# Kernel tuning notes

Measured on AMD Instinct MI355X. Metric: run time of the kernel, lower is better.

## Reference

```python
import math
import jax, jax.numpy as jnp
from jax import lax
import numpy as np

D_MODEL = 2048
BATCH = 32
SEQ = 256
DEPTH = 4
DEC_BATCH = 4
DEC_SEQ = 2048
PAST_LEN = 256

GRID_W = 64
WIN_R = 8
WIN_C = 16
N_HEADS_A = 16
HEAD_DIM_A = 64
W_A = N_HEADS_A * HEAD_DIM_A
Q_BLOCK = 128
N_HEADS_R = 16
HEAD_DIM_R = 64
W_R = N_HEADS_R * HEAD_DIM_R
LORA_W = 64
LORA_A = 64
LORA_G = 128
GN_EPS = 64e-5
W_C = 1024
POS_BANDS = 16
POS_EMB = 1 + 2 * POS_BANDS
FILTER_HIDDEN = 64
HY_TARGET = 1e-2
HY_FAST = 0.3
HY_SLOW = 1.5
D_FF = 4 * D_MODEL
N_MOD = 6
N_IN = 3 * W_A + 3 * W_R + 3 * W_C + 3 * D_MODEL
NORM_EPS = 1e-6
NEG_INF = -1e30


def rms_norm(x, g):
    xf = x.astype(jnp.float32)
    y = xf * lax.rsqrt(jnp.mean(xf * xf, -1, keepdims=True) + NORM_EPS)
    return (y * g.astype(jnp.float32)).astype(x.dtype)


def ada_modulation(cvec, w_mod, b_mod):
    m = jax.nn.silu(cvec) @ w_mod + b_mod
    return jnp.split(m[:, None, :], N_MOD, axis=-1)


def short_conv3(x, w, b):
    xp = jnp.pad(x, ((0, 0), (1, 1), (0, 0)))
    return xp[:, :-2] * w[0] + xp[:, 1:-1] * w[1] + xp[:, 2:] * w[2] + b


def attn_context(q, k, v):
    B, S, H, dh = q.shape
    nb = S // Q_BLOCK
    qb = jnp.moveaxis(q.reshape(B, nb, Q_BLOCK, H, dh), 1, 0)
    scale = HEAD_DIM_A ** -0.5

    def block(qi):
        s = jnp.einsum('bqhd,bkhd->bhqk', qi, k).astype(jnp.float32) * scale
        p = jax.nn.softmax(s, axis=-1).astype(v.dtype)
        return jnp.einsum('bhqk,bkhd->bqhd', p, v)

    o = lax.map(block, qb)
    return jnp.moveaxis(o, 0, 1).reshape(B, S, H * dh)


def na_indices(rows):
    wr = min(WIN_R, rows)
    r = np.arange(rows)
    r0 = np.clip(r - wr // 2, 0, rows - wr)
    key_rows = r0[:, None] + np.arange(wr)[None, :]
    dr = key_rows - r[:, None] + (WIN_R - 1)
    cq = np.arange(GRID_W)
    c0 = np.clip(cq - WIN_C // 2, 0, GRID_W - WIN_C)
    ck = np.arange(GRID_W)
    col_ok = (ck[None, :] >= c0[:, None]) & (ck[None, :] < c0[:, None] + WIN_C)
    dc = np.clip(ck[None, :] - cq[:, None], -(WIN_C - 1), WIN_C - 1) + (WIN_C - 1)
    mask = np.broadcast_to(col_ok[:, None, :], (GRID_W, wr, GRID_W)).reshape(GRID_W, wr * GRID_W)
    return wr, key_rows, dr, dc, mask


def attn_latent(q, k, v, k_ctx, v_ctx, rpb):
    B, L, H, dh = q.shape
    rows = L // GRID_W
    wr, key_rows, dr, dc, mask = na_indices(rows)
    nl = wr * GRID_W
    qg = q.reshape(B, rows, GRID_W, H, dh)
    kg = k.reshape(B, rows, GRID_W, H, dh)[:, key_rows].reshape(B, rows, nl, H, dh)
    vg = v.reshape(B, rows, GRID_W, H, dh)[:, key_rows].reshape(B, rows, nl, H, dh)
    scale = HEAD_DIM_A ** -0.5
    s_loc = jnp.einsum('brqhd,brkhd->bhrqk', qg, kg).astype(jnp.float32) * scale
    bias = rpb[:, dr[:, None, :, None], dc[None, :, None, :]]
    bias = bias.reshape(H, rows, GRID_W, nl).astype(jnp.float32)
    s_loc = jnp.where(mask, s_loc + bias[None], NEG_INF)
    s_ctx = jnp.einsum('brqhd,bkhd->bhrqk', qg, k_ctx).astype(jnp.float32) * scale
    p = jax.nn.softmax(jnp.concatenate([s_loc, s_ctx], -1), axis=-1).astype(v.dtype)
    o = (jnp.einsum('bhrqk,brkhd->brqhd', p[..., :nl], vg)
         + jnp.einsum('bhrqk,bkhd->brqhd', p[..., nl:], v_ctx))
    return o.reshape(B, L, H * dh)


def wkv_step(S, inp):
    r_t, w_t, k_t, v_t, kk_t, b_t = inp
    sa = jnp.einsum('behvk,behk->behv', S, -kk_t)
    S = S * w_t[..., None, :] + sa[..., None] * b_t[..., None, :] + v_t[..., None] * k_t[..., None, :]
    y = jnp.einsum('behvk,behk->behv', S, r_t)
    return S, y


def rwkv_branch(h, rkv, S0, lp):
    B, L, _ = h.shape
    f32 = jnp.float32
    heads = lambda t: t.reshape(t.shape[:-1] + (N_HEADS_R, HEAD_DIM_R))
    rkv = short_conv3(rkv, lp['wkv_conv_w'], lp['wkv_conv_b']).astype(f32)
    r, k, v = [heads(t) for t in jnp.split(rkv, 3, -1)]
    kk = k * heads(lp['wkv_k_k'].astype(f32))
    kk = kk * lax.rsqrt(jnp.sum(kk * kk, -1, keepdims=True) + 1e-12)
    lw = jnp.tanh(jnp.einsum('bld,edr->bler', h, lp['wkv_w1']).astype(f32))
    w_log = lp['wkv_w0'].astype(f32) + jnp.einsum('bler,erc->blec', lw, lp['wkv_w2'].astype(f32))
    decay = heads(jnp.exp(-jnp.exp(-jax.nn.softplus(-w_log) - 0.5)))
    la = jnp.einsum('bld,edr->bler', h, lp['wkv_a1']).astype(f32)
    a = heads(jax.nn.sigmoid(lp['wkv_a0'].astype(f32)
                             + jnp.einsum('bler,erc->blec', la, lp['wkv_a2'].astype(f32))))
    k_dir = k[:, :, None] * (1.0 + (a - 1.0) * heads(lp['wkv_k_a'].astype(f32)))
    kk_dir = jnp.broadcast_to(kk[:, :, None], a.shape)
    r_dir = jnp.broadcast_to(r[:, :, None], a.shape)
    v_dir = jnp.broadcast_to(v[:, :, None], a.shape)

    def orient(t):
        return jnp.stack([t[:, :, 0], jnp.flip(t[:, :, 1], 1)], 2)

    xs = tuple(jnp.moveaxis(orient(t), 1, 0)
               for t in (r_dir, decay, k_dir, v_dir, kk_dir, kk_dir * a))
    S_fin, ys = lax.scan(wkv_step, S0.astype(f32), xs)
    ys = jnp.moveaxis(ys, 0, 1)
    y = ys[:, :, 0] + jnp.flip(ys[:, :, 1], 1)
    mu = jnp.mean(y, -1, keepdims=True)
    var = jnp.mean(jnp.square(y - mu), -1, keepdims=True)
    yn = ((y - mu) * lax.rsqrt(var + GN_EPS)).reshape(B, L, W_R)
    yn = yn * lp['wkv_gn_g'].astype(f32) + lp['wkv_gn_b'].astype(f32)
    bonus = (jnp.sum(r * k * lp['wkv_r_k'].astype(f32), -1, keepdims=True) * v).reshape(B, L, W_R)
    g = (jax.nn.sigmoid(h @ lp['wkv_g1']) @ lp['wkv_g2']).astype(f32)
    return ((yn + bonus) * g).astype(h.dtype), S_fin


def hyena_pos_features(L):
    t = np.linspace(0.0, 1.0, L, dtype=np.float32)[:, None]
    w = 2.0 * np.pi * np.arange(L, dtype=np.float32)[:, None] / L
    f = np.linspace(1e-4, POS_BANDS - 1, POS_BANDS, dtype=np.float32)[None, :]
    z = np.concatenate([t, np.cos(f * w), -np.sin(f * w)], -1).astype(np.float32)
    dist = (np.abs(np.arange(L) - L // 2).astype(np.float32) / L)[:, None]
    deltas = np.abs(np.linspace(math.log(HY_TARGET) / HY_SLOW, math.log(HY_TARGET) / HY_FAST,
                                W_C, dtype=np.float32))[None, :]
    window = np.exp(-dist * deltas).astype(np.float32)
    return z, window


def hyena_branch(u, lp):
    B, L, _ = u.shape
    f32 = jnp.float32
    u = short_conv3(u, lp['hy_conv_w'], lp['hy_conv_b'])
    x0, x1, vv = jnp.split(u, 3, -1)
    z_pos, window = hyena_pos_features(L)
    freq = lp['hy_freq'].astype(f32)
    t = jnp.sin(freq * (z_pos @ lp['hy_f1'].astype(f32) + lp['hy_fb1'].astype(f32)))
    t = jnp.sin(freq * (t @ lp['hy_f2'].astype(f32) + lp['hy_fb2'].astype(f32)))
    filt = (t @ lp['hy_f3'].astype(f32)) * window
    filt = filt / (jnp.sum(jnp.abs(filt), 0, keepdims=True) + 1e-6)
    z = (vv * x1).astype(f32)
    n = 2 * L
    y = jnp.fft.irfft(jnp.fft.rfft(z, n=n, axis=1) * jnp.fft.rfft(filt, n=n, axis=0)[None],
                      n=n, axis=1)[:, L // 2: L // 2 + L]
    y = y + z * lp['hy_d'].astype(f32)
    return (x0.astype(f32) * y).astype(u.dtype)


def trunk_layer(x, cvec, lp, ctx_k=None, ctx_v=None, S0=None):
    B, L, _ = x.shape
    sh1, sc1, ga1, sh2, sc2, ga2 = ada_modulation(cvec, lp['w_mod'], lp['b_mod'])
    h = rms_norm(x, lp['ln1']) * (1.0 + sc1) + sh1
    proj = h @ lp['w_in']
    s1 = 3 * W_A
    s2 = s1 + 3 * W_R
    s3 = s2 + 3 * W_C
    qkv, rkv, hyu, gl = jnp.split(proj, [s1, s2, s3], -1)
    q, k, v = [t.reshape(B, L, N_HEADS_A, HEAD_DIM_A) for t in jnp.split(qkv, 3, -1)]
    if ctx_k is None:
        o_a = attn_context(q, k, v)
        S0 = jnp.zeros((B, 2, N_HEADS_R, HEAD_DIM_R, HEAD_DIM_R), jnp.float32)
    else:
        o_a = attn_latent(q, k, v, ctx_k, ctx_v, lp['rpb'])
    o_r, S_fin = rwkv_branch(h, rkv, S0, lp)
    o_c = hyena_branch(hyu, lp)
    g_a, g_r, g_c = jnp.split(jax.nn.sigmoid(gl), 3, -1)
    merged = g_a * (o_a @ lp['w_pa']) + g_r * (o_r @ lp['w_pr']) + g_c * (o_c @ lp['w_pc'])
    x = x + ga1 * (merged @ lp['w_out'])
    h2 = rms_norm(x, lp['ln2']) * (1.0 + sc2) + sh2
    f = jnp.square(jax.nn.relu(h2 @ lp['w_ff1'] + lp['b_ff1'])) @ lp['w_ff2'] + lp['b_ff2']
    x = x + ga2 * f
    return x, k, v, S_fin.astype(x.dtype)


def setup_inputs(seed: int = 0) -> dict:
    key = jax.random.key(seed)
    keys = iter(jax.random.split(key, 96))

    def nrm(shape, scale):
        return scale * jax.random.normal(next(keys), shape, jnp.float32)

    D = D_MODEL
    inp = {}
    inp['x_prompt'] = nrm((BATCH, SEQ, D), 1.0)
    inp['x_sample'] = nrm((DEC_BATCH, DEC_SEQ, D), 1.0)
    inp['cache_k'] = nrm((DEC_BATCH, DEPTH, PAST_LEN, N_HEADS_A, HEAD_DIM_A), 1.0)
    inp['cache_v'] = nrm((DEC_BATCH, DEPTH, PAST_LEN, N_HEADS_A, HEAD_DIM_A), 1.0)
    inp['state_wkv'] = nrm((DEC_BATCH, DEPTH, 2, N_HEADS_R, HEAD_DIM_R, HEAD_DIM_R), 0.5)
    inp['c'] = nrm((DEC_BATCH, D), 1.0)
    inp['c_ctx'] = nrm((D,), 1.0)
    inp['ln1_g'] = 1.0 + nrm((DEPTH, D), 0.01)
    inp['ln2_g'] = 1.0 + nrm((DEPTH, D), 0.01)
    inp['w_mod'] = nrm((DEPTH, D, N_MOD * D), 0.5 * D ** -0.5)
    inp['b_mod'] = nrm((DEPTH, N_MOD * D), 0.01)
    inp['w_in'] = nrm((DEPTH, D, N_IN), D ** -0.5)
    inp['rpb'] = nrm((DEPTH, N_HEADS_A, 2 * WIN_R - 1, 2 * WIN_C - 1), 0.1)
    inp['wkv_conv_w'] = nrm((DEPTH, 3, 3 * W_R), 0.5)
    inp['wkv_conv_b'] = nrm((DEPTH, 3 * W_R), 0.01)
    inp['wkv_w0'] = -1.0 + nrm((DEPTH, 2, W_R), 0.5)
    inp['wkv_w1'] = nrm((DEPTH, 2, D, LORA_W), D ** -0.5)
# ... rest of the reference not shown
```

## Files before the change

### kernel.hip

```cpp
#include <hip/hip_runtime.h>
#include <cstdio>
#include <cstdint>

#ifndef MK_MULTI
#define MK_MULTI 0
#endif

#define GAS __attribute__((address_space(1)))
#define LAS __attribute__((address_space(3)))
typedef unsigned short bf16;
typedef short bf16x8 __attribute__((ext_vector_type(8)));
typedef short s16x4 __attribute__((ext_vector_type(4)));
typedef float f32x4 __attribute__((ext_vector_type(4)));
typedef float f32x2 __attribute__((ext_vector_type(2)));
typedef float f32x16 __attribute__((ext_vector_type(16)));
typedef unsigned u32x4 __attribute__((ext_vector_type(4)));
typedef unsigned u32x2 __attribute__((ext_vector_type(2)));
typedef __bf16 bf16x2_t __attribute__((ext_vector_type(2)));

constexpr int D = 2048, DEPTH = 4, NPR = 8192  , M = 16384, DFF = 8192;
constexpr int NPROJ = 15872;
constexpr int COL_K = 1024, COL_V = 2048, COL_R = 3072, COL_X0 = 6144, COL_X1 = 7168, COL_VV = 8192, COL_GL = 9216, COL_LW = 15360, COL_G1A = 15488;
constexpr int L_P = 256, L_S = 2048;

// ... 117 lines not shown
}

struct Args { const float* in[N_INPUTS]; float* out; unsigned char* ws; int ph_lo, ph_hi; };
struct Frame {
    LAS unsigned char* lds;
    int tid, lane, wave, G, bid;
};
constexpr int LDS_ARGT = 131072 + 1024;
__device__ __forceinline__ const float* INP(const Frame& F, int k) {
    const LAS unsigned* t = (const LAS unsigned*)(F.lds + LDS_ARGT) + 2 * k;
    const unsigned lo = __builtin_amdgcn_readfirstlane(t[0]), hi = __builtin_amdgcn_readfirstlane(t[1]);
    return (const float*)(((unsigned long long)hi << 32) | lo);
}
__device__ __forceinline__ float* OUTP(const Frame& F) { return (float*)INP(F, 46); }
__device__ __forceinline__ unsigned char* WSP(const Frame& F) { return (unsigned char*)INP(F, 47); }

namespace pg8 {
constexpr int BM = 256, BK = 64, HALF = 128, HTB = HALF * BK * 2, STAGE_BYTES = 8 * HTB, NXCD = 8, WGM = 8;
__host__ __device__ __forceinline__ int lds_byte(int r, int c) { const int st = (r >> 4) * 2 + (c >> 5), rr = r & 15, cc = c & 31, ob = rr * 64 + cc * 2; return st * 1024 + (ob ^ (((ob >> 9) & 1) << 5)); }
__host__ __device__ __forceinline__ void stage_rc(int b, int& R, int& C) { const int st = b / 1024, sb = b % 1024, swz = sb ^ (((sb >> 9) & 1) << 5); R = (st >> 1) * 16 + swz / 64; C = (st & 1) * 32 + (swz % 64) / 2; }
__host__ __device__ __forceinline__ int perm32(int rho) { const int n = rho >> 4, i = rho & 15; return 8 * (i >> 2) + 4 * n + (i & 3); }

struct Unit { int pm, pn, br; };
struct Gemm { const bf16* A; const bf16* Bt; int lda, ldb, K; int a_br_stride  , a_br4_off  , b_br_tiles  ; };

struct Order {
    int nM, nN, nwg, G, c, nbr;
    __device__ void init(int Mrows, int N, int G_, int c_, int nbr_) { nM = Mrows / BM; nN = N / BM; nwg = nM * nN; G = G_; c = c_; nbr = nbr_; }
    __device__ bool next(int i, Unit& u) const {
        const int it = i / nbr; u.br = i - it * nbr;
        const long L = (long)it * G + c; if (L >= nwg) return false;
        int wgid = (int)L; { const int q = nwg / NXCD, r = nwg % NXCD, xcd = wgid % NXCD, off = wgid / NXCD; wgid = (xcd < r ? xcd * (q + 1) : r * (q + 1) + (xcd - r) * q) + off; }
        const int nig = WGM * nN, gid = wgid / nig, fm = gid * WGM, gsz = (nM - fm) < WGM ? (nM - fm) : WGM;
        u.pm = fm + ((wgid % nig) % gsz); u.pn = (wgid % nig) / gsz; return true;
    }
};
struct Order5 {
    Order o;
    __device__ void init(int Mrows, int G_, int c_) { o.init(Mrows, 20 * BM, G_, c_, 1); }
    __device__ bool next(int i, Unit& u) const { if (!o.next(i, u)) return false; u.br = u.pn >> 2; u.pn &= 3; return true; }
};

template <class Epi, class Sched>
__device__ __forceinline__ void gemm_phase(LAS unsigned char* lds, const Gemm g, const Sched& S, const Epi& E, int wave) {
    int tid = wave * 64 + lane_id(); asm volatile("" : "+v"(tid));
    const int wid = __builtin_amdgcn_readfirstlane(tid >> 6), lane = tid & 63, wr = wid >> 2, wc = wid & 3, fr = lane & 15, fq = lane >> 4;
    const int K = g.K, nt = K / BK;
    unsigned voffA[2], voffB[2];
#pragma unroll
    for (int i = 0; i < 2; ++i) { int R, C; stage_rc(tid * 16 + i * 8192, R, C); const int Rb = Epi::PERM ? ((R & ~31) + perm32(R & 31)) : R;
        voffA[i] = (unsigned)(R * g.lda + C) * 2u; voffB[i] = (unsigned)(Rb * g.ldb + C) * 2u; }
    const size_t kstep = (size_t)(BK * 2);
    const size_t hstepA = (size_t)HALF * g.lda * 2, hstepB = (size_t)HALF * g.ldb * 2;
    const unsigned ldsw = (unsigned)wid * 1024u;
    const int aoff = lds_byte(wr * 64 + fr, fq * 8), boff = lds_byte(wc * 32 + fr, fq * 8);
#define PG8_APTR(u) ((const char*)g.A + ((size_t)(u).pm * 256 * g.lda + (size_t)(u).br * g.a_br_stride + ((u).br == 4 ? g.a_br4_off : 0)) * 2)
#define PG8_BPTR(u) ((const char*)g.Bt + ((size_t)((u).br * g.b_br_tiles + (u).pn) * 256 * g.ldb) * 2)
#define PG8_SA(b, h) (((b) * 2 + (h)) * HTB)
#define PG8_SB(b, h) ((4 + (b) * 2 + (h)) * HTB)
#define PG8_STAGE(bufoff, gbase, voff) do { _Pragma("unroll") for (int _i = 0; _i < 2; ++_i) \
        __builtin_amdgcn_global_load_lds((const unsigned*)((const char*)(gbase) + (voff)[_i]), (LAS unsigned*)(lds + (bufoff) + ldsw + _i * 8192), 16, 0, 0); } while (0)
#define PG8_LDA(dst, b, h) do { _Pragma("unroll") for (int m = 0; m < 4; ++m) _Pragma("unroll") for (int k = 0; k < 2; ++k) dst[m][k] = *(const LAS bf16x8*)(lds + PG8_SA(b, h) + aoff + m * 2048 + k * 1024); } while (0)
#define PG8_LDB(dst, b, h) do { _Pragma("unroll") for (int n = 0; n < 2; ++n) _Pragma("unroll") for (int k = 0; k < 2; ++k) dst[n][k] = *(const LAS bf16x8*)(lds + PG8_SB(b, h) + boff + n * 2048 + k * 1024); } while (0)
#define PG8_MMA(ai, bj, At, Bt) do { __builtin_amdgcn_s_setprio(1); _Pragma("unroll") for (int m = 0; m < 4; ++m) _Pragma("unroll") for (int n = 0; n < 2; ++n) _Pragma("unroll") for (int k = 0; k < 2; ++k) \
        acc[ai][bj][m][n] = __builtin_amdgcn_mfma_f32_16x16x32_bf16(Bt[n][k], At[m][k], acc[ai][bj][m][n], 0, 0, 0); __builtin_amdgcn_s_setprio(0); } while (0)
#define PG8_WAIT_V(n) asm volatile("s_waitcnt vmcnt(" #n ")" ::: "memory")
#define PG8_WAIT_L(n) asm volatile("s_waitcnt lgkmcnt(" #n ")" ::: "memory")
#define PG8_BAR __builtin_amdgcn_s_barrier()
#define PG8_SCHED __builtin_amdgcn_sched_barrier(0)
    Unit cur, nxt; int ui = 0;
    if (!S.next(0, cur)) return;
    f32x4 acc[2][2][4][2];
#pragma unroll
    for (int a = 0; a < 2; ++a)
#pragma unroll
        for (int b = 0; b < 2; ++b)
#pragma unroll
            for (int m = 0; m < 4; ++m)
#pragma unroll
// ... 73 lines not shown
#pragma unroll
                for (int bj = 0; bj < 2; ++bj) {
                    f32x4 v0 = acc[ai][bj][m][0], v1 = acc[ai][bj][m][1];
                    if (mode == 1) { if (colb + bj * HALF < COL_G1A) {
#pragma unroll
                        for (int j = 0; j < 4; ++j) { v0[j] = tanhf(v0[j]); v1[j] = tanhf(v1[j]); } } }
                    else if (mode == 3) {
#pragma unroll
                        for (int j = 0; j < 4; ++j) { v0[j] = sigmoidf_(v0[j]); v1[j] = sigmoidf_(v1[j]); } }
                    else if (mode == 2) { const bool act = (colb + bj * HALF) < 15744;
#pragma unroll
                        for (int j = 0; j < 4; ++j) { v0[j] = act ? sigmoidf_(v0[j]) : 0.f; v1[j] = act ? sigmoidf_(v1[j]) : 0.f; } }
                    u32x4 w; w.x = cvtpk(v0[0], v0[1]); w.y = cvtpk(v0[2], v0[3]); w.z = cvtpk(v1[0], v1[1]); w.w = cvtpk(v1[2], v1[3]);
                    *(u32x4*)(rowp + bj * HALF) = w;
                    if (kv) { const int col = colb + bj * HALF; float* ob = (u.pn < 8) ? outk : outv; const int ch = col - ((u.pn < 8) ? COL_K : COL_V);
                        float* dst = ob + ((size_t)(((row >> 8) * 4 + layer) * 256 + (row & 255))) * 1024 + ch;
                        *(f32x4*)dst = v0; *(f32x4*)(dst + 4) = v1; }
                }
            }
    }
};
struct EpiLora2 {
    static constexpr bool PERM = true;
    float* dec; bf16* abuf; bf16* gbuf; const float* w0; const float* a0;
    __device__ __forceinline__ void operator()(const f32x4 (&acc)[2][2][4][2], const Unit& u, int wr, int wc, int fr, int fq) const {
        { int t_ = lane_id(); asm volatile("" : "+v"(t_)); fr = t_ & 15; fq = (t_ >> 4) & 3; }
        const int row0 = u.pm * BM + wr * 64 + fr, colb = u.pn * BM + wc * 32 + 8 * fq;
        const int br = u.br, e = br & 1;
        const float* bsrc = (br < 2) ? w0 + e * 1024 : a0 + e * 1024;
#pragma unroll
        for (int bj = 0; bj < 2; ++bj)
#pragma unroll
            for (int n = 0; n < 2; ++n) {
                const int ch = colb + bj * HALF + 4 * n;
                f32x4 b0 = (f32x4){0.f, 0.f, 0.f, 0.f};
                if (br < 4) b0 = *(const f32x4*)(bsrc + ch);
#pragma unroll
                for (int ai = 0; ai < 2; ++ai)
#pragma unroll
                    for (int m = 0; m < 4; ++m) {
                        const int row = row0 + ai * HALF + m * 16;
                        f32x4 v0 = acc[ai][bj][m][n] + b0;
                        if (br < 2) {
#pragma unroll
                            for (int j = 0; j < 4; ++j) v0[j] = -0.6065306597126334f * sigmoidf_(v0[j]);
                            *(f32x4*)(dec + ((size_t)row * 2 + e) * 1024 + ch) = v0;
                        } else {
                            if (br < 4) {
#pragma unroll
                                for (int j = 0; j < 4; ++j) v0[j] = sigmoidf_(v0[j]); }
                            bf16* dst = (br < 4) ? abuf + ((size_t)row * 2 + e) * 1024 + ch : gbuf + (size_t)row * 1024 + ch;
                            *(u32x2*)dst = (u32x2){cvtpk(v0[0], v0[1]), cvtpk(v0[2], v0[3])};
                        }
                        __builtin_amdgcn_sched_barrier(0);
                    }
            }
    }
};
struct EpiMerge {
    static constexpr bool PERM = true;
    const bf16* proj; bf16* merged;
    __device__ __forceinline__ void operator()(const f32x4 (&acc)[2][2][4][2], const Unit& u, int wr, int wc, int fr, int fq) const {
        { int t_ = lane_id(); asm volatile("" : "+v"(t_)); fr = t_ & 15; fq = (t_ >> 4) & 3; }
        const int row0 = u.pm * BM + wr * 64 + fr, colb = u.pn * BM + wc * 32 + 8 * fq;
        const int br = u.br;
#pragma unroll
        for (int ai = 0; ai < 2; ++ai)
#pragma unroll
            for (int m = 0; m < 4; ++m) {
// ... 46 lines not shown
    __device__ __forceinline__ void operator()(const f32x4 (&acc)[2][2][4][2], const Unit& u, int wr, int wc, int fr, int fq) const {
        { int t_ = lane_id(); asm volatile("" : "+v"(t_)); fr = t_ & 15; fq = (t_ >> 4) & 3; }
        const int row0 = u.pm * BM + wr * 64 + fr, colb = u.pn * BM + wc * 32 + 8 * fq;
        f32x4 bv[2][2];
#pragma unroll
        for (int bj = 0; bj < 2; ++bj)
#pragma unroll
            for (int n = 0; n < 2; ++n) bv[bj][n] = *(const f32x4*)(bias + colb + bj * HALF + 4 * n);
#pragma unroll
        for (int ai = 0; ai < 2; ++ai)
#pragma unroll
            for (int m = 0; m < 4; ++m) { bf16* rowp = U + (size_t)(row0 + ai * HALF + m * 16) * DFF + colb;
#pragma unroll
                for (int bj = 0; bj < 2; ++bj) { f32x4 v0 = acc[ai][bj][m][0] + bv[bj][0], v1 = acc[ai][bj][m][1] + bv[bj][1];
#pragma unroll
                    for (int j = 0; j < 4; ++j) { const float a = fmaxf(v0[j], 0.f), b = fmaxf(v1[j], 0.f); v0[j] = a * a; v1[j] = b * b; }
                    u32x4 w; w.x = cvtpk(v0[0], v0[1]); w.y = cvtpk(v0[2], v0[3]); w.z = cvtpk(v1[0], v1[1]); w.w = cvtpk(v1[2], v1[3]);
                    *(u32x4*)(rowp + bj * HALF) = w; } }
    }
};
}

__device__ __forceinline__ void transpose_item(const float* W, int K, int N, bf16* WT, int ldk, int row_off, LAS bf16* scr, int item, int lane) {
    const int nblk = N / 64, kb = item / nblk, nb = item % nblk, k0 = 64 * kb, n0 = 64 * nb;
    const float* src = W + (size_t)k0 * N + n0 + lane;
#pragma unroll 1
    for (int h = 0; h < 2; ++h) { float v[32];
#pragma unroll
        for (int i = 0; i < 32; ++i) v[i] = src[(size_t)(h * 32 + i) * N];
#pragma unroll
        for (int i = 0; i < 32; ++i) scr[(h * 32 + i) * 66 + lane] = f2bf(v[i]); }
    LDS_WAIT(); asm volatile("" ::: "memory");
    const int kc = lane & 7, ns = lane >> 3;
#pragma unroll
    for (int j = 0; j < 8; ++j) { const int n = 8 * j + ns; const LAS bf16* s = scr + (8 * kc) * 66 + n;
        u32x4 o; o.x = (unsigned)s[0] | ((unsigned)s[66] << 16); o.y = (unsigned)s[2 * 66] | ((unsigned)s[3 * 66] << 16); o.z = (unsigned)s[4 * 66] | ((unsigned)s[5 * 66] << 16); o.w = (unsigned)s[6 * 66] | ((unsigned)s[7 * 66] << 16);
        *(u32x4*)(WT + (size_t)(row_off + n0 + n) * ldk + k0 + 8 * kc) = o; }
    LDS_WAIT(); asm volatile("" ::: "memory");
}

__device__ __forceinline__ void convert_layer(const Frame& F, int l, LAS bf16* scr, int gw, int NGW) {
    unsigned char* ws = WSP(F);
        bf16* WinT = (bf16*)(ws + WS_WIN) + (size_t)l * NPROJ * D;
        {   const int n_items = (D / 64) * (15360 / 64); const float* W = INP(F, I_WIN) + (size_t)l * D * 15360;
            for (int it = gw; it < n_items; it += NGW) transpose_item(W, D, 15360, WinT, D, 0, scr, it, F.lane); }
        for (int e = 0; e < 2; ++e) {
            const int n_items = (D / 64);
            const float* W1 = INP(F, I_W1) + ((size_t)l * 2 + e) * D * 64; const float* A1 = INP(F, I_A1) + ((size_t)l * 2 + e) * D * 64;
            for (int it = gw; it < n_items; it += NGW) { transpose_item(W1, D, 64, WinT, D, COL_LW + e * 64, scr, it, F.lane); transpose_item(A1, D, 64, WinT, D, COL_LW + 128 + e * 64, scr, it, F.lane); }
        }
        {   const int n_items = (D / 64) * 2; const float* W = INP(F, I_G1) + (size_t)l * D * 128;
            for (int it = gw; it < n_items; it += NGW) transpose_item(W, D, 128, WinT, D, COL_LW + 256, scr, it, F.lane); }
        for (int i = gw * 64 + F.lane; i < 128 * D / 8; i += NGW * 64) ((u32x4*)(WinT + (size_t)15744 * D))[i] = (u32x4){0u, 0u, 0u, 0u};
        for (int br = 0; br < 3; ++br) { const float* W = INP(F, I_WPA + br) + (size_t)l * 1024 * D; bf16* WT = (bf16*)(ws + WS_WP) + ((size_t)l * 3 + br) * D * 1024;
            const int n_items = (1024 / 64) * (D / 64);
            for (int it = gw; it < n_items; it += NGW) transpose_item(W, 1024, D, WT, 1024, 0, scr, it, F.lane); }
        {   const float* W = INP(F, I_WOUT) + (size_t)l * D * D; bf16* WT = (bf16*)(ws + WS_WOUT) + (size_t)l * D * D; const int n_items = (D / 64) * (D / 64);
            for (int it = gw; it < n_items; it += NGW) transpose_item(W, D, D, WT, D, 0, scr, it, F.lane); }
        {   const float* W = INP(F, I_FF1) + (size_t)l * D * DFF; bf16* WT = (bf16*)(ws + WS_WFF1) + (size_t)l * D * DFF; const int n_items = (D / 64) * (DFF / 64);
            for (int it = gw; it < n_items; it += NGW) transpose_item(W, D, DFF, WT, D, 0, scr, it, F.lane); }
        {   const float* W = INP(F, I_FF2) + (size_t)l * D * DFF; bf16* WT = (bf16*)(ws + WS_WFF2) + (size_t)l * D * DFF; const int n_items = (DFF / 64) * (D / 64);
            for (int it = gw; it < n_items; it += NGW) transpose_item(W, DFF, D, WT, DFF, 0, scr, it, F.lane); }
        {   bf16* W2T = (bf16*)(ws + WS_W2T) + (size_t)l * 5120 * 256;
            const float* w2 = INP(F, I_W2) + (size_t)l * 2 * 64 * 1024; const float* a2 = INP(F, I_A2) + (size_t)l * 2 * 64 * 1024; const float* g2 = INP(F, I_G2) + (size_t)l * 128 * 1024;
            for (int it = gw; it < 16 * 6; it += NGW) { const int m = it / 16, sub = it % 16;
                const float* W = m == 0 ? w2 : (m == 1 ? w2 + 65536 : (m == 2 ? a2 : (m == 3 ? a2 + 65536 : (m == 4 ? g2 : g2 + 65536))));
                const int br = m < 4 ? m : 4, koff = m < 4 ? 64 * m : (m == 4 ? 128 : 192);
                transpose_item(W, 64, 1024, W2T + (size_t)br * 1024 * 256 + koff, 256, 0, scr, sub, F.lane); }
            for (int i = gw * 64 + F.lane; i < 5120 * 32; i += NGW * 64) { const int n = i >> 5, k8 = (i & 31) * 8, br = n >> 10;
                const bool nz = br == 4 ? (k8 >= 128) : (k8 >= 64 * br && k8 < 64 * br + 64);
                if (!nz) *(u32x4*)(W2T + (size_t)n * 256 + k8) = (u32x4){0u, 0u, 0u, 0u}; }
        }
    }

__device__ __forceinline__ void prologue0(const Frame& F, const Args& a) {
    unsigned char* ws = WSP(F);
    LAS bf16* scr = (LAS bf16*)(F.lds + F.wave * 16384);
    const int gw = F.bid * 8 + F.wave, NGW = F.G * 8;
    convert_layer(F, 0, scr, gw, NGW);
    {   const float* ck = INP(F, I_CK); const float* cv = INP(F, I_CV); bf16* ok = (bf16*)(ws + WS_CK); bf16* ov = (bf16*)(ws + WS_CV);
        const int n4 = 4 * 4 * 256 * 1024 / 4;
        for (int i = gw * 64 + F.lane; i < n4; i += NGW * 64) { const f32x4 x = ((const f32x4*)ck)[i], y = ((const f32x4*)cv)[i];
            ((u32x2*)ok)[i] = (u32x2){cvtpk(x[0], x[1]), cvtpk(x[2], x[3])}; ((u32x2*)ov)[i] = (u32x2){cvtpk(y[0], y[1]), cvtpk(y[2], y[3])}; }
    }
    {   LAS float* sv = (LAS float*)(F.lds + 65536);
        __syncthreads();
        for (int i = F.tid; i < 5 * D; i += 512) { const int r = i / D, d = i - r * D; const float x = (r == 0) ? INP(F, I_CCTX)[d] : INP(F, I_C)[(r - 1) * D + d]; sv[i] = x / (1.0f + __expf(-x)); }
        __syncthreads();
        float* PART = (float*)(ws + WS_Q);
        const int n_items = DEPTH * 48 * 8;
        for (int it = gw; it < n_items; it += NGW) {
            const int l = it / 384, rem = it % 384, jc = rem >> 3, ds = rem & 7, j4 = jc * 256 + 4 * F.lane;
            const float* W = INP(F, I_WMOD) + (size_t)l * D * 12288 + (size_t)(ds * 256) * 12288 + j4;
            f32x4 acc[5];
// ... 292 lines not shown
        float X[32];
#pragma unroll
        for (int i = 0; i < 32; ++i) {
            float s = (i == r) ? 1.f : 0.f;
#pragma unroll
            for (int jq = 0; jq < (i + 3) / 4; ++jq) { const f32x4 lv = *(const LAS f32x4*)(Lw + i * 36 + 4 * jq);
#pragma unroll
                for (int q = 0; q < 4; ++q) if (4 * jq + q < i) s += lv[q] * X[4 * jq + q]; }
            X[i] = s;
        }
        if (h == 0) { bf16* o = tinv + (size_t)unit * 1024 + r;
#pragma unroll
            for (int i = 0; i < 32; ++i) o[i * 32] = f2bf(X[i]); }
        LDS_WAIT(); asm volatile("" ::: "memory");
    }
}

__device__ __forceinline__ f32x4 exp4(f32x4 x) { return (f32x4){__expf(x[0]), __expf(x[1]), __expf(x[2]), __expf(x[3])}; }
__device__ __forceinline__ f32x4 rcp4(f32x4 x) { return (f32x4){__builtin_amdgcn_rcpf(x[0]), __builtin_amdgcn_rcpf(x[1]), __builtin_amdgcn_rcpf(x[2]), __builtin_amdgcn_rcpf(x[3])}; }
__device__ __forceinline__ void rwkv_prep_phase(const Frame& F, const Args& a, int layer) {
    unsigned char* ws = WSP(F);
    const bf16* proj = (const bf16*)(ws + WS_PROJ);
    const bf16* abuf = (const bf16*)(ws + WS_A);
    const float* logw = (const float*)(ws + WS_DEC);
    bf16* til = (bf16*)(ws + WS_TIL);
    float* bonus = (float*)(ws + WS_BONUS);
    float* wtb = (float*)(ws + WS_WTB);
    const float* cw = INP(F, I_CW) + (size_t)layer * 3 * 3072; const float* cb = INP(F, I_CB) + (size_t)layer * 3072;
    for (int item = F.wave * F.G + F.bid; item < 2048; item += 8 * F.G) {
        int lane = lane_id(); asm volatile("" : "+v"(lane));
        const int run = item >> 2, tok0 = run * 32, cg = item & 3, c4 = cg * 256 + 4 * lane, head = cg * 4 + (lane >> 4), hl = 4 * (lane & 15);
        const int t0 = tok0 < NPR ? (tok0 & 255) : ((tok0 - NPR) & 2047), L = tok0 < NPR ? L_P : L_S;
        const f32x4 kkw = *(const f32x4*)(INP(F, I_KK) + layer * 1024 + c4), kaw = *(const f32x4*)(INP(F, I_KA) + layer * 1024 + c4), rkw = *(const f32x4*)(INP(F, I_RK) + layer * 1024 + c4);
        f32x4 tot1 = (f32x4){0.f, 0.f, 0.f, 0.f};
#pragma unroll 1
        for (int q = 0; q < 4; ++q) { f32x4 t[8];
#pragma unroll
          for (int i = 0; i < 8; ++i) t[i] = *(const f32x4*)(logw + ((size_t)(tok0 + 8 * q + i) * 2 + 1) * 1024 + c4);
#pragma unroll
          for (int i = 0; i < 8; ++i) tot1 += t[i]; }
        f32x4 pre0 = (f32x4){0.f, 0.f, 0.f, 0.f}, pre1 = pre0, e0prev = (f32x4){1.f, 1.f, 1.f, 1.f};
        const bf16* pbase = proj + (size_t)tok0 * NPROJ + COL_R + c4;
#pragma unroll 1
        for (int ch = 0; ch < 8; ++ch) {
            const float* cwp = cw; const float* cbp = cb; asm volatile("" : "+s"(cwp), "+s"(cbp));
            f32x4 w[3][3], bs[3];
#pragma unroll
            for (int s = 0; s < 3; ++s) { bs[s] = *(const f32x4*)(cbp + s * 1024 + c4);
#pragma unroll
                for (int tp = 0; tp < 3; ++tp) w[s][tp] = *(const f32x4*)(cwp + tp * 3072 + s * 1024 + c4); }
            u32x2 rows[6][3], av[4][2]; f32x4 lw[4][2];
#pragma unroll
            for (int i = 0; i < 6; ++i) { const int tt = ch * 4 + i - 1, t = t0 + tt; const bool ok = (t >= 0) && (t < L);
#pragma unroll
                for (int s = 0; s < 3; ++s) rows[i][s] = ok ? *(const u32x2*)(pbase + (long)tt * NPROJ + s * 1024) : (u32x2){0u, 0u}; }
#pragma unroll
            for (int i = 0; i < 4; ++i) { const size_t tok = (size_t)(tok0 + ch * 4 + i); av[i][0] = *(const u32x2*)(abuf + (tok * 2 + 0) * 1024 + c4); av[i][1] = *(const u32x2*)(abuf + (tok * 2 + 1) * 1024 + c4);
                lw[i][0] = *(const f32x4*)(logw + (tok * 2 + 0) * 1024 + c4); lw[i][1] = *(const f32x4*)(logw + (tok * 2 + 1) * 1024 + c4); }
#pragma unroll
            for (int i = 0; i < 4; ++i) {
                const size_t tok = (size_t)(tok0 + ch * 4 + i);
                f32x4 x[3];
#pragma unroll
                for (int s = 0; s < 3; ++s) x[s] = unpack4(rows[i][s]) * w[s][0] + unpack4(rows[i + 1][s]) * w[s][1] + unpack4(rows[i + 2][s]) * w[s][2] + bs[s];
                const f32x4 rr = x[0], k0 = x[1], vv = x[2];
                f32x4 kk = k0 * kkw;
                const float ssq = row_sum16((kk[0] * kk[0] + kk[1] * kk[1]) + (kk[2] * kk[2] + kk[3] * kk[3]));
                kk = kk * (1.0f / sqrtf(ssq + 1e-12f));
                const f32x4 a0 = unpack4(av[i][0]), a1 = unpack4(av[i][1]);
                const f32x4 kd0 = k0 * (1.0f + (a0 - 1.0f) * kaw), kd1 = k0 * (1.0f + (a1 - 1.0f) * kaw);
                const f32x4 rk = rr * k0 * rkw;
                const float bsum = row_sum16((rk[0] + rk[1]) + (rk[2] + rk[3]));
                pre0 += lw[i][0];
                const f32x4 e0 = exp4(pre0), ie0 = rcp4(e0);
                const f32x4 l1 = tot1 - pre1; pre1 += lw[i][1];
                const f32x4 e1 = exp4(l1), ie1 = rcp4(e1), e1prev = exp4(l1 - lw[i][1]);
                bf16* o = til + (tok * 16 + head) * TILP + hl;
                *(u32x2*)(o) = pack4(-kk * e0prev); *(u32x2*)(o + 64) = pack4(kk * a0 * ie0); *(u32x2*)(o + 128) = pack4(kd0 * ie0); *(u32x2*)(o + 192) = pack4(rr * e0);
                *(u32x2*)(o + 256) = pack4(-kk * e1prev); *(u32x2*)(o + 320) = pack4(kk * a1 * ie1); *(u32x2*)(o + 384) = pack4(kd1 * ie1); *(u32x2*)(o + 448) = pack4(rr * e1);
                *(u32x2*)(o + 512) = pack4(vv);
                e0prev = e0;
// ... 9 lines not shown
}

__device__ __forceinline__ bf16x8 packf(const f32x16& x, int s) {
    u32x4 p; p.x = cvtpk(x[8 * s + 0], x[8 * s + 1]); p.y = cvtpk(x[8 * s + 2], x[8 * s + 3]); p.z = cvtpk(x[8 * s + 4], x[8 * s + 5]); p.w = cvtpk(x[8 * s + 6], x[8 * s + 7]);
    return __builtin_bit_cast(bf16x8, p);
}
#define MFMA32(a, b, c) __builtin_amdgcn_mfma_f32_32x32x16_bf16((a), (b), (c), 0, 0, 0)

#define TR8(F0, F1, F2, F3, A, O0, O1, O2, O3) do { s16x4 l0_, h0_, l1_, h1_, l2_, h2_, l3_, h3_; \
    asm volatile("ds_read_b64_tr_b16 %0, %8 offset:%9\n\tds_read_b64_tr_b16 %1, %8 offset:%9+1024\n\tds_read_b64_tr_b16 %2, %8 offset:%10\n\tds_read_b64_tr_b16 %3, %8 offset:%10+1024\n\t" \
                 "ds_read_b64_tr_b16 %4, %8 offset:%11\n\tds_read_b64_tr_b16 %5, %8 offset:%11+1024\n\tds_read_b64_tr_b16 %6, %8 offset:%12\n\tds_read_b64_tr_b16 %7, %8 offset:%12+1024\n\ts_waitcnt lgkmcnt(0)" \
                 : "=&v"(l0_), "=&v"(h0_), "=&v"(l1_), "=&v"(h1_), "=&v"(l2_), "=&v"(h2_), "=&v"(l3_), "=&v"(h3_) : "v"(A), "n"(O0), "n"(O1), "n"(O2), "n"(O3)); \
    F0 = __builtin_shufflevector(l0_, h0_, 0, 1, 2, 3, 4, 5, 6, 7); F1 = __builtin_shufflevector(l1_, h1_, 0, 1, 2, 3, 4, 5, 6, 7); \
    F2 = __builtin_shufflevector(l2_, h2_, 0, 1, 2, 3, 4, 5, 6, 7); F3 = __builtin_shufflevector(l3_, h3_, 0, 1, 2, 3, 4, 5, 6, 7); } while (0)
#define TR4(F0, F1, A, O0, O1) do { s16x4 l0_, h0_, l1_, h1_; \
    asm volatile("ds_read_b64_tr_b16 %0, %4 offset:%5\n\tds_read_b64_tr_b16 %1, %4 offset:%5+1024\n\tds_read_b64_tr_b16 %2, %4 offset:%6\n\tds_read_b64_tr_b16 %3, %4 offset:%6+1024\n\ts_waitcnt lgkmcnt(0)" \
                 : "=&v"(l0_), "=&v"(h0_), "=&v"(l1_), "=&v"(h1_) : "v"(A), "n"(O0), "n"(O1)); \
    F0 = __builtin_shufflevector(l0_, h0_, 0, 1, 2, 3, 4, 5, 6, 7); F1 = __builtin_shufflevector(l1_, h1_, 0, 1, 2, 3, 4, 5, 6, 7); } while (0)
template <int V> struct IC { static constexpr int value = V; };
__device__ __forceinline__ void hyena_post_phase(const Frame& F, const Args& a, int layer, LAS bf16* tl, int gw, int NGW);
constexpr int CS_BUF = 23552, CS_AT = 0, CS_BT = 4096, CS_KT = 8192, CS_RT = 12288, CS_VV = 16384, CS_TI = 20480, CS_WT = 22528;
__device__ __forceinline__ void rwkv_cscan_phase(const Frame& F, const Args& a, int layer) {
    if (F.wave >= 2) {
        if (F.wave < 6) { LAS bf16* sl = (LAS bf16*)(F.lds + 4 * CS_BUF + (F.wave - 2) * 8704); const int gw = F.bid * 4 + (F.wave - 2), NGW = F.G * 4;
            hyena_post_phase(F, a, layer, sl, gw, NGW);
            if (layer + 1 < DEPTH) convert_layer(F, layer + 1, sl, gw, NGW); }
        return; }
    unsigned char* ws = WSP(F);
    const bf16* til = (const bf16*)(ws + WS_TIL);
    const bf16* tinv = (const bf16*)(ws + WS_TINV);
    const float* wtb = (const float*)(ws + WS_WTB);
    float* Y = (float*)(ws + WS_H);
    const int lane = F.lane, r = lane & 31, h = lane >> 5;
    const int i16 = lane & 15, tq = i16 >> 2, tp = i16 & 3, blk = (lane >> 4) & 1;
    LAS unsigned char* lbase = F.lds + F.wave * (2 * CS_BUF);
    const int slot = F.wave * F.G + F.bid, nslot = 2 * F.G;
    const int nsamp = 256;
    for (int item = slot; item < 2304; item += (slot < nsamp) ? 2304 : (nslot - nsamp)) {
        const bool sample = item < 256; const int hc = sample ? item : item - 256, chain = hc >> 1, vt = hc & 1;
        const int hd = chain & 15, e = (chain >> 4) & 1, b = chain >> 5;
        const int NC = sample ? (L_S / 32) : (L_P / 32), tokb = sample ? NPR + b * L_S : b * L_P;
        f32x16 ST[2];
        if (sample) { const float* s0 = INP(F, I_ST) + ((((size_t)b * 4 + layer) * 2 + e) * 16 + hd) * 4096;
#pragma unroll
            for (int kt = 0; kt < 2; ++kt)
#pragma unroll
                for (int g = 0; g < 4; ++g) { const f32x4 v = *(const f32x4*)(s0 + (32 * vt + r) * 64 + 32 * kt + 8 * g + 4 * h);
                    ST[kt][4 * g] = v[0]; ST[kt][4 * g + 1] = v[1]; ST[kt][4 * g + 2] = v[2]; ST[kt][4 * g + 3] = v[3]; }
        } else {
// ... 294 lines not shown

    if (EN(20) && IN(0)) { FRESH(); prologue0(F, args); SEAM(0); }
    if (EN(21) && IN(1)) { FRESH(); prologue1(F, args); SEAM(1); }

    bf16* Hb = (bf16*)(ws + WS_H); bf16* proj = (bf16*)(ws + WS_PROJ); bf16* oall = (bf16*)(ws + WS_OALL);
    float* x = OUTP(F);
#pragma unroll 1
    for (int l = 0; l < DEPTH; ++l) {
        const int pb = PH_LAYER0 + l * NPL;
        asm volatile("" : "+s"(lo), "+s"(hi));
        const float* mod = (const float*)(ws + WS_MOD) + (size_t)l * 5 * 12288;
        if (EN(0) && IN(pb + 0)) { FRESH();
            norm_phase(F, l == 0 ? INP(F, I_XP) : x, l == 0 ? INP(F, I_XS) : x + (size_t)NPR * D, l == 0 ? x : nullptr, INP(F, I_LN1) + l * D, mod, 0, 1, Hb);
            SEAM(pb + 0);
        }
        if (EN(1) && IN(pb + 1)) { FRESH();
            pg8::Gemm g{Hb, (const bf16*)(ws + WS_WIN) + (size_t)l * NPROJ * D, D, D, D, 0, 0, 0};
            pg8::Order S; S.init(M, NPROJ, F.G, F.bid, 1);
            pg8::EpiProj E{proj, x + OUT_CK, x + OUT_CV, l};
            pg8::gemm_phase(F.lds, g, S, E, F.wave);
            SEAM(pb + 1);
        }
        if (EN(2) && IN(pb + 2)) { FRESH();
            {   pg8::Gemm g{proj + COL_LW, (const bf16*)(ws + WS_W2T) + (size_t)l * 5120 * 256, NPROJ, 256, 256, 0, 128, 4};
                pg8::Order5 S; S.init(M, F.G, F.bid);
                pg8::EpiLora2 E{(float*)(ws + WS_DEC), (bf16*)(ws + WS_A), (bf16*)(ws + WS_G), INP(F, I_W0) + l * 2048, INP(F, I_A0) + l * 2048};
                pg8::gemm_phase(F.lds, g, S, E, F.wave); }
            FRESH(); attention_phase(F, args, l);
            FRESH(); hyena_prep_phase(F, args, l);
            SEAM(pb + 2);
        }
        if (EN(3) && IN(pb + 3)) { FRESH(); rwkv_prep_phase(F, args, l); FRESH(); hyena_conv_phase(F, args, l); SEAM(pb + 3); }
        if (EN(4) && IN(pb + 4)) { FRESH(); rwkv_cscan_phase(F, args, l); SEAM(pb + 4); }
        if (EN(5) && IN(pb + 5)) { FRESH(); rwkv_post_phase(F, args, l); SEAM(pb + 5); }
        if (EN(6) && IN(pb + 6)) { FRESH();
            pg8::Gemm g{oall, (const bf16*)(ws + WS_WP) + (size_t)l * 3 * D * 1024, 3072, 1024, 1024, 1024, 0, 8};
            pg8::Order S; S.init(M, D, F.G, F.bid, 3);
            pg8::EpiMerge E{proj, Hb};
            pg8::gemm_phase(F.lds, g, S, E, F.wave);
            SEAM(pb + 6);
        }
        if (EN(7) && IN(pb + 7)) { FRESH();
            pg8::Gemm g{Hb, (const bf16*)(ws + WS_WOUT) + (size_t)l * D * D, D, D, D, 0, 0, 0};
            pg8::Order S; S.init(M, D, F.G, F.bid, 1);
            pg8::EpiResid E{x, mod + 2 * D, nullptr, 1.0f};
            pg8::gemm_phase(F.lds, g, S, E, F.wave);
            SEAM(pb + 7);
        }
        if (EN(8) && IN(pb + 8)) { FRESH(); norm_phase(F, x, x + (size_t)NPR * D, nullptr, INP(F, I_LN2) + l * D, mod, 3, 4, Hb); SEAM(pb + 8); }
// ... 47 lines not shown
```

Before: 13.00 ms.

## Halve LoRA GEMM K, store decay in bf16, simplify weight transpose

The LoRA second-stage GEMM drops from K=256 to K=128 by pairing branches and offsetting the A pointer per branch pair, which removes half the zero-padded reduction. The decay buffer is written and read as bf16 instead of f32, halving its traffic. Weight transposition now goes straight from registers to global memory with 32-row items instead of staging through LDS, and it uses six waves instead of four during the scan phase. The bf16 decay values lose precision, and the transpose now issues strided global reads with no LDS staging.

```diff
diff --git a/kernel.hip b/kernel.hip
--- a/kernel.hip
+++ b/kernel.hip
@@ -163,7 +163,7 @@
 __host__ __device__ __forceinline__ int perm32(int rho) { const int n = rho >> 4, i = rho & 15; return 8 * (i >> 2) + 4 * n + (i & 3); }
 
 struct Unit { int pm, pn, br; };
-struct Gemm { const bf16* A; const bf16* Bt; int lda, ldb, K; int a_br_stride  , a_br4_off  , b_br_tiles  ; };
+struct Gemm { const bf16* A; const bf16* Bt; int lda, ldb, K; int a_br_stride  , a_pair_off  , b_br_tiles  ; };
 
 struct Order {
     int nM, nN, nwg, G, c, nbr;
@@ -186,7 +186,7 @@
 __device__ __forceinline__ void gemm_phase(LAS unsigned char* lds, const Gemm g, const Sched& S, const Epi& E, int wave) {
     int tid = wave * 64 + lane_id(); asm volatile("" : "+v"(tid));
     const int wid = __builtin_amdgcn_readfirstlane(tid >> 6), lane = tid & 63, wr = wid >> 2, wc = wid & 3, fr = lane & 15, fq = lane >> 4;
-    const int K = g.K, nt = K / BK;
+    const int K = g.K; int nt = K / BK; asm volatile("" : "+s"(nt));
     unsigned voffA[2], voffB[2];
 #pragma unroll
     for (int i = 0; i < 2; ++i) { int R, C; stage_rc(tid * 16 + i * 8192, R, C); const int Rb = Epi::PERM ? ((R & ~31) + perm32(R & 31)) : R;
@@ -195,7 +195,7 @@
     const size_t hstepA = (size_t)HALF * g.lda * 2, hstepB = (size_t)HALF * g.ldb * 2;
     const unsigned ldsw = (unsigned)wid * 1024u;
     const int aoff = lds_byte(wr * 64 + fr, fq * 8), boff = lds_byte(wc * 32 + fr, fq * 8);
-#define PG8_APTR(u) ((const char*)g.A + ((size_t)(u).pm * 256 * g.lda + (size_t)(u).br * g.a_br_stride + ((u).br == 4 ? g.a_br4_off : 0)) * 2)
+#define PG8_APTR(u) ((const char*)g.A + ((size_t)(u).pm * 256 * g.lda + (size_t)(u).br * g.a_br_stride + (size_t)((u).br >> 1) * g.a_pair_off) * 2)
 #define PG8_BPTR(u) ((const char*)g.Bt + ((size_t)((u).br * g.b_br_tiles + (u).pn) * 256 * g.ldb) * 2)
 #define PG8_SA(b, h) (((b) * 2 + (h)) * HTB)
 #define PG8_SB(b, h) ((4 + (b) * 2 + (h)) * HTB)
@@ -315,7 +315,7 @@
 };
 struct EpiLora2 {
     static constexpr bool PERM = true;
-    float* dec; bf16* abuf; bf16* gbuf; const float* w0; const float* a0;
+    bf16* dec; bf16* abuf; bf16* gbuf; const float* w0; const float* a0;
     __device__ __forceinline__ void operator()(const f32x4 (&acc)[2][2][4][2], const Unit& u, int wr, int wc, int fr, int fq) const {
         { int t_ = lane_id(); asm volatile("" : "+v"(t_)); fr = t_ & 15; fq = (t_ >> 4) & 3; }
         const int row0 = u.pm * BM + wr * 64 + fr, colb = u.pn * BM + wc * 32 + 8 * fq;
@@ -337,7 +337,7 @@
                         if (br < 2) {
 #pragma unroll
                             for (int j = 0; j < 4; ++j) v0[j] = -0.6065306597126334f * sigmoidf_(v0[j]);
-                            *(f32x4*)(dec + ((size_t)row * 2 + e) * 1024 + ch) = v0;
+                            *(u32x2*)(dec + ((size_t)row * 2 + e) * 1024 + ch) = (u32x2){cvtpk(v0[0], v0[1]), cvtpk(v0[2], v0[3])};
                         } else {
                             if (br < 4) {
 #pragma unroll
@@ -430,54 +430,47 @@
 }
 
 __device__ __forceinline__ void transpose_item(const float* W, int K, int N, bf16* WT, int ldk, int row_off, LAS bf16* scr, int item, int lane) {
-    const int nblk = N / 64, kb = item / nblk, nb = item % nblk, k0 = 64 * kb, n0 = 64 * nb;
-    const float* src = W + (size_t)k0 * N + n0 + lane;
-#pragma unroll 1
-    for (int h = 0; h < 2; ++h) { float v[32];
-#pragma unroll
-        for (int i = 0; i < 32; ++i) v[i] = src[(size_t)(h * 32 + i) * N];
-#pragma unroll
-        for (int i = 0; i < 32; ++i) scr[(h * 32 + i) * 66 + lane] = f2bf(v[i]); }
-    LDS_WAIT(); asm volatile("" ::: "memory");
-    const int kc = lane & 7, ns = lane >> 3;
-#pragma unroll
-    for (int j = 0; j < 8; ++j) { const int n = 8 * j + ns; const LAS bf16* s = scr + (8 * kc) * 66 + n;
-        u32x4 o; o.x = (unsigned)s[0] | ((unsigned)s[66] << 16); o.y = (unsigned)s[2 * 66] | ((unsigned)s[3 * 66] << 16); o.z = (unsigned)s[4 * 66] | ((unsigned)s[5 * 66] << 16); o.w = (unsigned)s[6 * 66] | ((unsigned)s[7 * 66] << 16);
-        *(u32x4*)(WT + (size_t)(row_off + n0 + n) * ldk + k0 + 8 * kc) = o; }
-    LDS_WAIT(); asm volatile("" ::: "memory");
+    const int nblk = N / 64, kb = item / nblk, nb = item % nblk, k0 = 32 * kb, n = 64 * nb + lane;
+    const float* src = W + (size_t)k0 * N + n;
+    float v[32];
+#pragma unroll
+    for (int i = 0; i < 32; ++i) v[i] = src[(size_t)i * N];
+    bf16* dst = WT + (size_t)(row_off + n) * ldk + k0;
+#pragma unroll
+    for (int q = 0; q < 4; ++q) *(u32x4*)(dst + 8 * q) = (u32x4){cvtpk(v[8 * q], v[8 * q + 1]), cvtpk(v[8 * q + 2], v[8 * q + 3]), cvtpk(v[8 * q + 4], v[8 * q + 5]), cvtpk(v[8 * q + 6], v[8 * q + 7])};
+    (void)scr; (void)K;
 }
 
 __device__ __forceinline__ void convert_layer(const Frame& F, int l, LAS bf16* scr, int gw, int NGW) {
     unsigned char* ws = WSP(F);
         bf16* WinT = (bf16*)(ws + WS_WIN) + (size_t)l * NPROJ * D;
-        {   const int n_items = (D / 64) * (15360 / 64); const float* W = INP(F, I_WIN) + (size_t)l * D * 15360;
+        {   const int n_items = (D / 32) * (15360 / 64); const float* W = INP(F, I_WIN) + (size_t)l * D * 15360;
             for (int it = gw; it < n_items; it += NGW) transpose_item(W, D, 15360, WinT, D, 0, scr, it, F.lane); }
         for (int e = 0; e < 2; ++e) {
-            const int n_items = (D / 64);
+            const int n_items = (D / 32);
             const float* W1 = INP(F, I_W1) + ((size_t)l * 2 + e) * D * 64; const float* A1 = INP(F, I_A1) + ((size_t)l * 2 + e) * D * 64;
             for (int it = gw; it < n_items; it += NGW) { transpose_item(W1, D, 64, WinT, D, COL_LW + e * 64, scr, it, F.lane); transpose_item(A1, D, 64, WinT, D, COL_LW + 128 + e * 64, scr, it, F.lane); }
         }
-        {   const int n_items = (D / 64) * 2; const float* W = INP(F, I_G1) + (size_t)l * D * 128;
+        {   const int n_items = (D / 32) * 2; const float* W = INP(F, I_G1) + (size_t)l * D * 128;
             for (int it = gw; it < n_items; it += NGW) transpose_item(W, D, 128, WinT, D, COL_LW + 256, scr, it, F.lane); }
         for (int i = gw * 64 + F.lane; i < 128 * D / 8; i += NGW * 64) ((u32x4*)(WinT + (size_t)15744 * D))[i] = (u32x4){0u, 0u, 0u, 0u};
         for (int br = 0; br < 3; ++br) { const float* W = INP(F, I_WPA + br) + (size_t)l * 1024 * D; bf16* WT = (bf16*)(ws + WS_WP) + ((size_t)l * 3 + br) * D * 1024;
-            const int n_items = (1024 / 64) * (D / 64);
+            const int n_items = (1024 / 32) * (D / 64);
             for (int it = gw; it < n_items; it += NGW) transpose_item(W, 1024, D, WT, 1024, 0, scr, it, F.lane); }
-        {   const float* W = INP(F, I_WOUT) + (size_t)l * D * D; bf16* WT = (bf16*)(ws + WS_WOUT) + (size_t)l * D * D; const int n_items = (D / 64) * (D / 64);
+        {   const float* W = INP(F, I_WOUT) + (size_t)l * D * D; bf16* WT = (bf16*)(ws + WS_WOUT) + (size_t)l * D * D; const int n_items = (D / 32) * (D / 64);
             for (int it = gw; it < n_items; it += NGW) transpose_item(W, D, D, WT, D, 0, scr, it, F.lane); }
-        {   const float* W = INP(F, I_FF1) + (size_t)l * D * DFF; bf16* WT = (bf16*)(ws + WS_WFF1) + (size_t)l * D * DFF; const int n_items = (D / 64) * (DFF / 64);
+        {   const float* W = INP(F, I_FF1) + (size_t)l * D * DFF; bf16* WT = (bf16*)(ws + WS_WFF1) + (size_t)l * D * DFF; const int n_items = (D / 32) * (DFF / 64);
             for (int it = gw; it < n_items; it += NGW) transpose_item(W, D, DFF, WT, D, 0, scr, it, F.lane); }
-        {   const float* W = INP(F, I_FF2) + (size_t)l * D * DFF; bf16* WT = (bf16*)(ws + WS_WFF2) + (size_t)l * D * DFF; const int n_items = (DFF / 64) * (D / 64);
+        {   const float* W = INP(F, I_FF2) + (size_t)l * D * DFF; bf16* WT = (bf16*)(ws + WS_WFF2) + (size_t)l * D * DFF; const int n_items = (DFF / 32) * (D / 64);
             for (int it = gw; it < n_items; it += NGW) transpose_item(W, DFF, D, WT, DFF, 0, scr, it, F.lane); }
-        {   bf16* W2T = (bf16*)(ws + WS_W2T) + (size_t)l * 5120 * 256;
+        {   bf16* W2T = (bf16*)(ws + WS_W2T) + (size_t)l * 5120 * 128;
             const float* w2 = INP(F, I_W2) + (size_t)l * 2 * 64 * 1024; const float* a2 = INP(F, I_A2) + (size_t)l * 2 * 64 * 1024; const float* g2 = INP(F, I_G2) + (size_t)l * 128 * 1024;
-            for (int it = gw; it < 16 * 6; it += NGW) { const int m = it / 16, sub = it % 16;
+            for (int it = gw; it < 32 * 6; it += NGW) { const int m = it / 32, sub = it % 32;
                 const float* W = m == 0 ? w2 : (m == 1 ? w2 + 65536 : (m == 2 ? a2 : (m == 3 ? a2 + 65536 : (m == 4 ? g2 : g2 + 65536))));
-                const int br = m < 4 ? m : 4, koff = m < 4 ? 64 * m : (m == 4 ? 128 : 192);
-                transpose_item(W, 64, 1024, W2T + (size_t)br * 1024 * 256 + koff, 256, 0, scr, sub, F.lane); }
-            for (int i = gw * 64 + F.lane; i < 5120 * 32; i += NGW * 64) { const int n = i >> 5, k8 = (i & 31) * 8, br = n >> 10;
-                const bool nz = br == 4 ? (k8 >= 128) : (k8 >= 64 * br && k8 < 64 * br + 64);
-                if (!nz) *(u32x4*)(W2T + (size_t)n * 256 + k8) = (u32x4){0u, 0u, 0u, 0u}; }
+                const int br = m < 4 ? m : 4, koff = m < 4 ? 64 * (m & 1) : (m == 4 ? 0 : 64);
+                transpose_item(W, 64, 1024, W2T + (size_t)br * 1024 * 128 + koff, 128, 0, scr, sub, F.lane); }
+            for (int i = gw * 64 + F.lane; i < 4096 * 8; i += NGW * 64) { const int n = i >> 3, k8 = (i & 7) * 8, br = n >> 10;
+                *(u32x4*)(W2T + (size_t)n * 128 + ((br & 1) ? 0 : 64) + k8) = (u32x4){0u, 0u, 0u, 0u}; }
         }
     }
 
@@ -816,7 +809,7 @@
     unsigned char* ws = WSP(F);
     const bf16* proj = (const bf16*)(ws + WS_PROJ);
     const bf16* abuf = (const bf16*)(ws + WS_A);
-    const float* logw = (const float*)(ws + WS_DEC);
+    const bf16* logw = (const bf16*)(ws + WS_DEC);
     bf16* til = (bf16*)(ws + WS_TIL);
     float* bonus = (float*)(ws + WS_BONUS);
     float* wtb = (float*)(ws + WS_WTB);
@@ -830,7 +823,7 @@
 #pragma unroll 1
         for (int q = 0; q < 4; ++q) { f32x4 t[8];
 #pragma unroll
-          for (int i = 0; i < 8; ++i) t[i] = *(const f32x4*)(logw + ((size_t)(tok0 + 8 * q + i) * 2 + 1) * 1024 + c4);
+          for (int i = 0; i < 8; ++i) t[i] = unpack4(*(const u32x2*)(logw + ((size_t)(tok0 + 8 * q + i) * 2 + 1) * 1024 + c4));
 #pragma unroll
           for (int i = 0; i < 8; ++i) tot1 += t[i]; }
         f32x4 pre0 = (f32x4){0.f, 0.f, 0.f, 0.f}, pre1 = pre0, e0prev = (f32x4){1.f, 1.f, 1.f, 1.f};
@@ -850,7 +843,7 @@
                 for (int s = 0; s < 3; ++s) rows[i][s] = ok ? *(const u32x2*)(pbase + (long)tt * NPROJ + s * 1024) : (u32x2){0u, 0u}; }
 #pragma unroll
             for (int i = 0; i < 4; ++i) { const size_t tok = (size_t)(tok0 + ch * 4 + i); av[i][0] = *(const u32x2*)(abuf + (tok * 2 + 0) * 1024 + c4); av[i][1] = *(const u32x2*)(abuf + (tok * 2 + 1) * 1024 + c4);
-                lw[i][0] = *(const f32x4*)(logw + (tok * 2 + 0) * 1024 + c4); lw[i][1] = *(const f32x4*)(logw + (tok * 2 + 1) * 1024 + c4); }
+                lw[i][0] = unpack4(*(const u32x2*)(logw + (tok * 2 + 0) * 1024 + c4)); lw[i][1] = unpack4(*(const u32x2*)(logw + (tok * 2 + 1) * 1024 + c4)); }
 #pragma unroll
             for (int i = 0; i < 4; ++i) {
                 const size_t tok = (size_t)(tok0 + ch * 4 + i);
@@ -906,9 +899,9 @@
 constexpr int CS_BUF = 23552, CS_AT = 0, CS_BT = 4096, CS_KT = 8192, CS_RT = 12288, CS_VV = 16384, CS_TI = 20480, CS_WT = 22528;
 __device__ __forceinline__ void rwkv_cscan_phase(const Frame& F, const Args& a, int layer) {
     if (F.wave >= 2) {
-        if (F.wave < 6) { LAS bf16* sl = (LAS bf16*)(F.lds + 4 * CS_BUF + (F.wave - 2) * 8704); const int gw = F.bid * 4 + (F.wave - 2), NGW = F.G * 4;
-            hyena_post_phase(F, a, layer, sl, gw, NGW);
-            if (layer + 1 < DEPTH) convert_layer(F, layer + 1, sl, gw, NGW); }
+        if (F.wave < 6) { LAS bf16* sl = (LAS bf16*)(F.lds + 4 * CS_BUF + (F.wave - 2) * 8704);
+            hyena_post_phase(F, a, layer, sl, F.bid * 4 + (F.wave - 2), F.G * 4); }
+        if (layer + 1 < DEPTH) convert_layer(F, layer + 1, nullptr, F.bid * 6 + (F.wave - 2), F.G * 6);
         return; }
     unsigned char* ws = WSP(F);
     const bf16* til = (const bf16*)(ws + WS_TIL);
@@ -1249,9 +1242,9 @@
             SEAM(pb + 1);
         }
         if (EN(2) && IN(pb + 2)) { FRESH();
-            {   pg8::Gemm g{proj + COL_LW, (const bf16*)(ws + WS_W2T) + (size_t)l * 5120 * 256, NPROJ, 256, 256, 0, 128, 4};
+            {   pg8::Gemm g{proj + COL_LW, (const bf16*)(ws + WS_W2T) + (size_t)l * 5120 * 128, NPROJ, 128, 128, 0, 128, 4};
                 pg8::Order5 S; S.init(M, F.G, F.bid);
-                pg8::EpiLora2 E{(float*)(ws + WS_DEC), (bf16*)(ws + WS_A), (bf16*)(ws + WS_G), INP(F, I_W0) + l * 2048, INP(F, I_A0) + l * 2048};
+                pg8::EpiLora2 E{(bf16*)(ws + WS_DEC), (bf16*)(ws + WS_A), (bf16*)(ws + WS_G), INP(F, I_W0) + l * 2048, INP(F, I_A0) + l * 2048};
                 pg8::gemm_phase(F.lds, g, S, E, F.wave); }
             FRESH(); attention_phase(F, args, l);
             FRESH(); hyena_prep_phase(F, args, l);
```

Result: no change. 12.85 ms (-1.2%).
